# Kernel optimization log

Measured on AMD Instinct MI355X. Metric: run time of the kernel, lower is better.

## Reference

```python
import jax, jax.numpy as jnp
from jax import lax

D_MODEL = 1024
BATCH = 1
SEQ = 16384
DEPTH = 2
DEC_BATCH = 128
DEC_SEQ = 8
PAST_LEN = 16384

N_A_LAYERS = DEPTH // 2
N_B_LAYERS = DEPTH - N_A_LAYERS
HEAD_DIM = 64
POOL_W = (3 * D_MODEL) // 4
POOL_WINDOWS = (2, 4, 8, 16)
POOL_GROUPS = len(POOL_WINDOWS)
POOL_GW = POOL_W // POOL_GROUPS
POOL_PAD = max(POOL_WINDOWS) - 1
N_Q_HEADS = POOL_W // HEAD_DIM
N_KV_HEADS = 4
GROUP = N_Q_HEADS // N_KV_HEADS
SWA_W = N_Q_HEADS * HEAD_DIM
KV_W = N_KV_HEADS * HEAD_DIM
WINDOW = 128
BLOCK = WINDOW
N_MEM = 256
MEM_HEADS = 4
MEM_W = MEM_HEADS * HEAD_DIM
ROT_DIM = HEAD_DIM // 4
ROPE_THETA = 500000.0
EPS = 1e-6


def rms_norm(x, g):
    xf = x.astype(jnp.float32)
    y = xf * lax.rsqrt(jnp.mean(xf * xf, axis=-1, keepdims=True) + EPS)
    return (y * g.astype(jnp.float32)).astype(x.dtype)


def rope_partial(x, pos):
    half = ROT_DIM // 2
    inv = ROPE_THETA ** (-jnp.arange(half, dtype=jnp.float32) * 2.0 / ROT_DIM)
    ang = pos.astype(jnp.float32)[:, None] * inv[None, :]
    cos = jnp.cos(ang)[:, None, :]
    sin = jnp.sin(ang)[:, None, :]
    xf = x.astype(jnp.float32)
    x1, x2, rest = xf[..., :half], xf[..., half:ROT_DIM], xf[..., ROT_DIM:]
    out = jnp.concatenate([x1 * cos - x2 * sin, x2 * cos + x1 * sin, rest], axis=-1)
    return out.astype(x.dtype)


def pool_mixer(u_ext, pos, mix_w, scale):
    T = u_ext.shape[1] - POOL_PAD
    uf = u_ext.astype(jnp.float32)
    cs = jnp.concatenate([jnp.zeros_like(uf[:, :1]), jnp.cumsum(uf, axis=1)], axis=1)
    u_new = uf[:, POOL_PAD:]
    outs = []
    for g, w in enumerate(POOL_WINDOWS):
        sl = slice(g * POOL_GW, (g + 1) * POOL_GW)
        win = cs[:, POOL_PAD + 1:POOL_PAD + 1 + T, sl] - cs[:, POOL_PAD + 1 - w:POOL_PAD + 1 - w + T, sl]
        cnt = jnp.minimum(pos + 1, w).astype(jnp.float32)[None, :, None]
        d = win / cnt - u_new[:, :, sl]
        outs.append(jnp.einsum('btc,cd->btd', d, mix_w[g].astype(jnp.float32)))
    y = jnp.concatenate(outs, axis=-1) * scale.astype(jnp.float32)
    return y.astype(u_ext.dtype)


def memory_kv(mem, g, w, k_gain):
    B, M, _ = mem.shape
    k, v = jnp.split(rms_norm(mem, g) @ w, [MEM_W], axis=-1)
    k = rms_norm(k.reshape(B, M, MEM_HEADS, HEAD_DIM), k_gain)
    return k, v.reshape(B, M, MEM_HEADS, HEAD_DIM)


def memory_branch(qm, gm, q_gain, mk, mv):
    B, T, _ = qm.shape
    q = rms_norm(qm.reshape(B, T, MEM_HEADS, HEAD_DIM), q_gain)
    s = jnp.einsum('bthd,bmhd->bhtm', q.astype(jnp.float32), mk.astype(jnp.float32)) * HEAD_DIM ** -0.5
    p = jax.nn.softmax(s, axis=-1)
    o = jnp.einsum('bhtm,bmhd->bthd', p, mv.astype(jnp.float32)).astype(qm.dtype)
    return o.reshape(B, T, MEM_W) * jax.nn.silu(gm)


def sink_softmax(s, mask, sinks):
    s = jnp.where(mask, s, -jnp.inf)
    sk = sinks.astype(jnp.float32).reshape(N_KV_HEADS, GROUP, 1, 1)
    m = jnp.maximum(jnp.max(s, axis=-1, keepdims=True), sk)
    p = jnp.exp(s - m)
    return p / (jnp.sum(p, axis=-1, keepdims=True) + jnp.exp(sk - m))


def swa_banded(q, k, v, sinks):
    B, S = q.shape[:2]
    nb = S // BLOCK
    qb = q.reshape(B, nb, BLOCK, N_KV_HEADS, GROUP, HEAD_DIM).astype(jnp.float32)

    def band(t):
        tb = t.reshape(B, nb, BLOCK, N_KV_HEADS, HEAD_DIM).astype(jnp.float32)
        prev = jnp.concatenate([jnp.zeros_like(tb[:, :1]), tb[:, :-1]], axis=1)
        return jnp.concatenate([prev, tb], axis=2)

    kk, vv = band(k), band(v)
    s = jnp.einsum('bnqhgd,bnkhd->bnhgqk', qb, kk) * HEAD_DIM ** -0.5
    qpos = jnp.arange(BLOCK)
    kpos = jnp.arange(2 * BLOCK) - BLOCK
    diff = qpos[:, None] - kpos[None, :]
    blk = jnp.arange(nb)[:, None, None] * BLOCK
    mask = (diff >= 0) & (diff < WINDOW) & (blk + kpos[None, None, :] >= 0)
    p = sink_softmax(s, mask[None, :, None, None], sinks)
    o = jnp.einsum('bnhgqk,bnkhd->bnqhgd', p, vv)
    return o.reshape(B, S, SWA_W).astype(q.dtype)


def swa_window(q, k_all, v_all, q_pos, k_pos, sinks):
    B, T = q.shape[:2]
    qg = q.reshape(B, T, N_KV_HEADS, GROUP, HEAD_DIM).astype(jnp.float32)
    s = jnp.einsum('bqhgd,bkhd->bhgqk', qg, k_all.astype(jnp.float32)) * HEAD_DIM ** -0.5
    diff = q_pos[:, None] - k_pos[None, :]
    mask = (diff >= 0) & (diff < WINDOW)
    p = sink_softmax(s, mask, sinks)
    o = jnp.einsum('bhgqk,bkhd->bqhgd', p, v_all.astype(jnp.float32))
    return o.reshape(B, T, SWA_W).astype(q.dtype)


def forward(x, pos, pool_prefix, swa_past_k, swa_past_v, mem_k, mem_v,
            norm_a, w_in_a, pool_mix_w, pool_scale, w_out_a, kv_norm, w_kv, k_norm,
            norm_b, w_in_b, q_norm, sinks, w_out_b, mem_q_norm):
    B, T, _ = x.shape
    new_pool = []
    for i in range(N_A_LAYERS):
        z = rms_norm(x, norm_a[i]) @ w_in_a[i]
        u, gp, qm, gm = jnp.split(z, [POOL_W, 2 * POOL_W, 2 * POOL_W + MEM_W], axis=-1)
        u_ext = jnp.concatenate([pool_prefix[i].astype(u.dtype), u], axis=1)
        yp = pool_mixer(u_ext, pos, pool_mix_w[i], pool_scale[i]) * jax.nn.silu(gp)
        ym = memory_branch(qm, gm, mem_q_norm[i], mem_k[i], mem_v[i])
        x = x + jnp.concatenate([yp, ym], axis=-1) @ w_out_a[i]
        new_pool.append(u_ext[:, -POOL_PAD:])
    k, v = jnp.split(rms_norm(x, kv_norm) @ w_kv, [KV_W], axis=-1)
    k = rope_partial(rms_norm(k.reshape(B, T, N_KV_HEADS, HEAD_DIM), k_norm), pos)
    v = v.reshape(B, T, N_KV_HEADS, HEAD_DIM)
    if swa_past_k is None:
        keep = min(WINDOW, T)
        new_k, new_v = k[:, -keep:], v[:, -keep:]
    else:
        L = swa_past_k.shape[1]
        k_all = jnp.concatenate([swa_past_k.astype(k.dtype), k], axis=1)
        v_all = jnp.concatenate([swa_past_v.astype(v.dtype), v], axis=1)
        k_pos = pos[0] - L + jnp.arange(L + T)
        new_k, new_v = k_all[:, -L:], v_all[:, -L:]
    for j in range(N_B_LAYERS):
        li = N_A_LAYERS + j
        z = rms_norm(x, norm_b[j]) @ w_in_b[j]
        q, gq, qm, gm = jnp.split(z, [SWA_W, 2 * SWA_W, 2 * SWA_W + MEM_W], axis=-1)
        q = rope_partial(rms_norm(q.reshape(B, T, N_Q_HEADS, HEAD_DIM), q_norm[j]), pos)
        if swa_past_k is None:
            o = swa_banded(q, k, v, sinks[j])
        else:
            o = swa_window(q, k_all, v_all, pos, k_pos, sinks[j])
        ys = o * jax.nn.silu(gq)
        ym = memory_branch(qm, gm, mem_q_norm[li], mem_k[li], mem_v[li])
        x = x + jnp.concatenate([ys, ym], axis=-1) @ w_out_b[j]
    return x, jnp.stack(new_pool), new_k, new_v


def setup_inputs(seed: int = 0) -> dict:
    key = jax.random.key(seed)
    ks = jax.random.split(key, 26)
    f32 = jnp.float32

    def nrm(k, shape, scale=1.0):
        return jax.random.normal(k, shape, f32) * scale

    def gain(k, shape):
        return 1.0 + 0.02 * jax.random.normal(k, shape, f32)

    w_buf = min(WINDOW, PAST_LEN)
    return {
        "x_prompt": nrm(ks[0], (BATCH, SEQ, D_MODEL)),
        "x_sample": nrm(ks[1], (DEC_BATCH, DEC_SEQ, D_MODEL)),
        "state_pool": nrm(ks[2], (N_A_LAYERS, DEC_BATCH, POOL_PAD, POOL_W)),
        "cache_swa_k": nrm(ks[3], (DEC_BATCH, w_buf, N_KV_HEADS, HEAD_DIM)),
        "cache_swa_v": nrm(ks[4], (DEC_BATCH, w_buf, N_KV_HEADS, HEAD_DIM)),
        "cache_mem_k": nrm(ks[5], (DEPTH, DEC_BATCH, N_MEM, MEM_HEADS, HEAD_DIM)),
        "cache_mem_v": nrm(ks[6], (DEPTH, DEC_BATCH, N_MEM, MEM_HEADS, HEAD_DIM)),
        "mem_prompt": nrm(ks[7], (BATCH, N_MEM, D_MODEL)),
        "norm_a": gain(ks[8], (N_A_LAYERS, D_MODEL)),
        "w_in_a": nrm(ks[9], (N_A_LAYERS, D_MODEL, 2 * POOL_W + 2 * MEM_W), D_MODEL ** -0.5),
        "pool_mix_w": nrm(ks[10], (N_A_LAYERS, POOL_GROUPS, POOL_GW, POOL_GW), POOL_GW ** -0.5),
        "pool_scale": 1.0 + 0.1 * jax.random.normal(ks[11], (N_A_LAYERS, POOL_W), f32),
        "w_out_a": nrm(ks[12], (N_A_LAYERS, POOL_W + MEM_W, D_MODEL), (POOL_W + MEM_W) ** -0.5),
        "kv_norm": gain(ks[13], (D_MODEL,)),
        "w_kv": nrm(ks[14], (D_MODEL, 2 * KV_W), D_MODEL ** -0.5),
        "k_norm": gain(ks[15], (HEAD_DIM,)),
        "norm_b": gain(ks[16], (N_B_LAYERS, D_MODEL)),
        "w_in_b": nrm(ks[17], (N_B_LAYERS, D_MODEL, 2 * SWA_W + 2 * MEM_W), D_MODEL ** -0.5),
        "q_norm": gain(ks[18], (N_B_LAYERS, HEAD_DIM)),
        "sinks": nrm(ks[19], (N_B_LAYERS, N_Q_HEADS), 1.0),
        "w_out_b": nrm(ks[20], (N_B_LAYERS, SWA_W + MEM_W, D_MODEL), (SWA_W + MEM_W) ** -0.5),
        "mem_norm": gain(ks[21], (DEPTH, D_MODEL)),
        "w_mem_kv": nrm(ks[22], (DEPTH, D_MODEL, 2 * MEM_W), D_MODEL ** -0.5),
        "mem_q_norm": gain(ks[23], (DEPTH, HEAD_DIM)),
        "mem_k_norm": gain(ks[24], (DEPTH, HEAD_DIM)),
    }


def reference(x_prompt, x_sample, state_pool, cache_swa_k, cache_swa_v, cache_mem_k, cache_mem_v, mem_prompt,
              norm_a, w_in_a, pool_mix_w, pool_scale, w_out_a, kv_norm, w_kv, k_norm,
              norm_b, w_in_b, q_norm, sinks, w_out_b, mem_norm, w_mem_kv, mem_q_norm, mem_k_norm):
    mk_list, mv_list = [], []
    for l in range(DEPTH):
        mk, mv = memory_kv(mem_prompt, mem_norm[l], w_mem_kv[l], mem_k_norm[l])
        mk_list.append(mk)
        mv_list.append(mv)
    mem_k_prompt = jnp.stack(mk_list)
    mem_v_prompt = jnp.stack(mv_list)

    weights = (norm_a, w_in_a, pool_mix_w, pool_scale, w_out_a, kv_norm, w_kv, k_norm,
               norm_b, w_in_b, q_norm, sinks, w_out_b, mem_q_norm)

    bp, s_len, _ = x_prompt.shape
    pool_zero = jnp.zeros((N_A_LAYERS, bp, POOL_PAD, POOL_W), x_prompt.dtype)
    y_prompt, pool_p, swa_k_p, swa_v_p = forward(
        x_prompt, jnp.arange(s_len), pool_zero, None, None, mem_k_prompt, mem_v_prompt, *weights)

    pos_s = PAST_LEN + jnp.arange(x_sample.shape[1])
    y_sample, pool_s, swa_k_s, swa_v_s = forward(
        x_sample, pos_s, state_pool, cache_swa_k, cache_swa_v, cache_mem_k, cache_mem_v, *weights)

    return (y_prompt, y_sample, pool_p, pool_s, swa_k_p, swa_v_p, swa_k_s, swa_v_s, mem_k_prompt, mem_v_prompt)
```

## Files before the change

### kernel.hip

```cpp
#include <hip/hip_runtime.h>
#include <hip/hip_cooperative_groups.h>
#include <cstdio>
#include <cmath>
namespace cg = cooperative_groups;

#ifndef MULTI_LAUNCH
#define MULTI_LAUNCH 0
#endif

typedef unsigned short bf16;
typedef short bf16x8 __attribute__((ext_vector_type(8)));
typedef short s16x4 __attribute__((ext_vector_type(4)));
typedef float f32x16 __attribute__((ext_vector_type(16)));
typedef float f32x4 __attribute__((ext_vector_type(4)));
typedef unsigned u32x4 __attribute__((ext_vector_type(4)));
typedef unsigned u32x2 __attribute__((ext_vector_type(2)));
#define DI __device__ __forceinline__
#define MFMA32(a, b, c) __builtin_amdgcn_mfma_f32_32x32x16_bf16((a), (b), (c), 0, 0, 0)

constexpr int NTOK = 17408, NPR = 16384, DM = 1024;
constexpr float EPS = 1e-6f;
constexpr float LOG2E = 1.4426950408889634f;
constexpr size_t O_Y = 0, O_POOLP = 17825792, O_POOLS = 17837312, O_SKP = 19311872, O_SVP = 19344640,
                 O_SKS = 19377408, O_SVS = 23571712, O_MKP = 27766016, O_MVP = 27897088;
// ... 448 lines not shown
        const u32x2 gg = *(const u32x2*)(gate + d0);
        u32x2 ov = {pack2(o[dt][4 * g4] * inv * bflo(gg[0]), o[dt][4 * g4 + 1] * inv * bfhi(gg[0])),
                    pack2(o[dt][4 * g4 + 2] * inv * bflo(gg[1]), o[dt][4 * g4 + 3] * inv * bfhi(gg[1]))};
        *(u32x2*)(dst + d0) = ov;
      }
  }
}
DI void attn_store_rows(const f32x16 (&o)[2], float l, int lane, char* slab, bf16* dst0, const bf16* gate0, int ldg) {
  const int r = lane & 31, h = lane >> 5;
  const float lt = l + __shfl_xor(l, 32);
  const float inv = 1.f / lt;
#pragma unroll
  for (int dt = 0; dt < 2; ++dt)
#pragma unroll
    for (int g4 = 0; g4 < 4; ++g4) {
      const int d0 = dt * 32 + g4 * 8 + 4 * h;
      u32x2 ov = {pack2(o[dt][4 * g4] * inv, o[dt][4 * g4 + 1] * inv), pack2(o[dt][4 * g4 + 2] * inv, o[dt][4 * g4 + 3] * inv)};
      *(u32x2*)(slab + r * 144 + d0 * 2) = ov;
    }
  asm volatile("s_waitcnt lgkmcnt(0)" ::: "memory");
#pragma unroll
  for (int i = 0; i < 4; ++i) {
    const int row = i * 8 + (lane >> 3), c8 = lane & 7;
    const u32x4 t = *(const u32x4*)(slab + row * 144 + c8 * 16);
    const u32x4 g = *(const u32x4*)(gate0 + (size_t)row * ldg + c8 * 8);
    u32x4 ov;
#pragma unroll
    for (int e = 0; e < 4; ++e) ov[e] = pack2(bflo(t[e]) * bflo(g[e]), bfhi(t[e]) * bfhi(g[e]));
    *(u32x4*)(dst0 + (size_t)row * 1024 + c8 * 8) = ov;
  }
  asm volatile("s_waitcnt lgkmcnt(0)" ::: "memory");
}
DI void load_q(bf16x8 (&qf)[4], const bf16* qrow, int h) {
#pragma unroll
  for (int ks = 0; ks < 4; ++ks) qf[ks] = *(const bf16x8*)(qrow + ks * 16 + 8 * h);
}
template <int NROWS>
DI void stage_bf16(char* img, const bf16* src, int ld, bool vimg, int zero_below) {
  const int tid = threadIdx.x;
#pragma unroll
  for (int i = 0; i < NROWS / 64; ++i) {
    const int id = tid + 512 * i, row = id >> 3, kc = id & 7;
    u32x4 t = {0u, 0u, 0u, 0u};
    if (row >= zero_below) t = *(const u32x4*)(src + (ptrdiff_t)row * ld + kc * 8);
    const int sw = vimg ? (kc ^ (((row >> 1) & 1) << 2)) : (kc ^ ((row >> 1) & 7));
    *(u32x4*)(img + row * 128 + (sw << 4)) = t;
  }
}

DI void mem_attn_prompt(const Params& p, int layer, int unit, char* smem) {
  const int tt = unit >> 2, hh = unit & 3;
  const int lane = threadIdx.x & 63, w = threadIdx.x >> 6, r = lane & 31, h = lane >> 5;
  const int ldz = layer ? 2560 : 2048, qcol = layer ? 2048 : 1536, gcol = layer ? 2304 : 1792;
  char* kimg = smem; char* vimg = smem + 32768;
  stage_bf16<256>(kimg, p.mkb + (size_t)layer * 65536 + hh * 64, 256, false, 0);
  stage_bf16<256>(vimg, p.mkb + 131072 + (size_t)layer * 65536 + hh * 64, 256, true, 0);
  const int tok = tt * 256 + w * 32 + r;
  bf16x8 qf[4];
  load_q(qf, p.z + (size_t)tok * ldz + qcol + hh * 64, h);
  __syncthreads();
  float m = -1e30f, l = 0.f;
  f32x16 o[2];
#pragma unroll
  for (int dt = 0; dt < 2; ++dt)
#pragma unroll
    for (int i = 0; i < 16; ++i) o[dt][i] = 0.f;
#pragma unroll 1
  for (int c = 0; c < 4; ++c) attn_chunk<false>(qf, kimg + c * 8192, vimg + c * 8192, m, l, o, lane, 0, 63);
  {
    const int tok0 = tt * 256 + w * 32;
    attn_store_rows(o, l, lane, smem + 98304 + w * 4608, p.act + (size_t)tok0 * 1024 + 768 + hh * 64, p.z + (size_t)tok0 * ldz + gcol + hh * 64, ldz);
  }
  __syncthreads();
}
DI void swa_prompt(const Params& p, int unit, char* smem) {
  const int n = unit >> 2, kvh = unit & 3;
  const int lane = threadIdx.x & 63, w = threadIdx.x >> 6, r = lane & 31, h = lane >> 5;
  char* kimg = smem; char* vimg = smem + 49152;
  const bf16* kv0 = p.z + (ptrdiff_t)(n * 256 - 128) * 2560 + kvh * 64;
  const int zb = n == 0 ? 128 : 0;
  stage_bf16<384>(kimg, kv0, 2560, false, zb);
  stage_bf16<384>(vimg, kv0 + 256, 2560, true, zb);
  __syncthreads();
  const int t = w * 32 + r, tok = n * 256 + t;
  const int klo = (n == 0 && t + 1 < 128) ? 128 : t + 1, khi = t + 128;
  const int c0 = (32 * w + 1) >> 6, c1 = (32 * w + 159) >> 6;
#pragma unroll 1
  for (int g = 0; g < 3; ++g) {
    const int head = kvh * 3 + g;
    bf16x8 qf[4];
    load_q(qf, p.z + (size_t)tok * 2560 + 512 + head * 64, h);
    float m = p.sinks[head] * LOG2E, l = h == 0 ? 1.f : 0.f;
    f32x16 o[2];
#pragma unroll
    for (int dt = 0; dt < 2; ++dt)
#pragma unroll
      for (int i = 0; i < 16; ++i) o[dt][i] = 0.f;
#pragma unroll 1
    for (int c = c0; c <= c1; ++c) attn_chunk<true>(qf, kimg + c * 8192, vimg + c * 8192, m, l, o, lane, klo - 64 * c, khi - 64 * c);
    attn_store_rows(o, l, lane, smem + 98304 + w * 4608, p.act + (size_t)(n * 256 + w * 32) * 1024 + head * 64, p.z + (size_t)(n * 256 + w * 32) * 2560 + 1280 + head * 64, 2560);
  }
  __syncthreads();
}
template <bool SWA>
DI void stage_wave_kv(char* kimg, char* vimg, const float* ksrc, const float* vsrc, int key0, int nvalid, const bf16* extra, int nextra, int head,
                      float* kcopy, float* vcopy, int lane) {
  f32x4 ka[8], kb[8], va[8], vb[8];
#pragma unroll
  for (int i = 0; i < 8; ++i) {
    const int id = lane + 64 * i, key = id >> 3, kc = id & 7, kk = key0 + key;
    ka[i] = kb[i] = va[i] = vb[i] = (f32x4){0.f, 0.f, 0.f, 0.f};
    if (kk < nvalid) {
      const size_t o = (size_t)kk * 256 + head * 64 + kc * 8;
      ka[i] = *(const f32x4*)(ksrc + o); kb[i] = *(const f32x4*)(ksrc + o + 4);
      va[i] = *(const f32x4*)(vsrc + o); vb[i] = *(const f32x4*)(vsrc + o + 4);
    } else if (SWA && kk - nvalid < nextra) {
      const bf16* e = extra + (size_t)(kk - nvalid) * 2560 + head * 64 + kc * 8;
      ka[i] = __builtin_bit_cast(f32x4, *(const u32x4*)e); va[i] = __builtin_bit_cast(f32x4, *(const u32x4*)(e + 256));
    }
  }
#pragma unroll
  for (int i = 0; i < 8; ++i) {
    const int id = lane + 64 * i, key = id >> 3, kc = id & 7, kk = key0 + key;
    u32x4 tk = __builtin_bit_cast(u32x4, ka[i]), tv = __builtin_bit_cast(u32x4, va[i]);
    if (kk < nvalid) {
      if (SWA && kk >= 8) {
        const size_t o = (size_t)(kk - 8) * 256 + head * 64 + kc * 8;
        *(f32x4*)(kcopy + o) = ka[i]; *(f32x4*)(kcopy + o + 4) = kb[i];
        *(f32x4*)(vcopy + o) = va[i]; *(f32x4*)(vcopy + o + 4) = vb[i];
      }
      tk = (u32x4){pack2(ka[i][0], ka[i][1]), pack2(ka[i][2], ka[i][3]), pack2(kb[i][0], kb[i][1]), pack2(kb[i][2], kb[i][3])};
      tv = (u32x4){pack2(va[i][0], va[i][1]), pack2(va[i][2], va[i][3]), pack2(vb[i][0], vb[i][1]), pack2(vb[i][2], vb[i][3])};
    }
    *(u32x4*)(kimg + key * 128 + ((kc ^ ((key >> 1) & 7)) << 4)) = tk;
    *(u32x4*)(vimg + key * 128 + ((kc ^ (((key >> 1) & 1) << 2)) << 4)) = tv;
  }
}
template <bool SWA>
DI void decode_unit(const Params& p, int layer, int unit, char* smem) {
  const int tid = threadIdx.x, lane = tid & 63, w = tid >> 6, r = lane & 31, h = lane >> 5;
  const int b = unit >> 1, hd = (unit & 1) * 2 + (w >> 2), c = w & 3;
  const int ldz = (SWA || layer) ? 2560 : 2048;
  char* kimg = smem + w * 16384; char* vimg = kimg + 8192;
  const int t = r & 7, g = SWA ? ((r >> 3) > 2 ? 2 : (r >> 3)) : 0;
  const int qhead = SWA ? hd * 3 + g : hd;
  const int qcol = SWA ? 512 : (layer ? 2048 : 1536);
  const int tok = NPR + b * 8 + t;
  bf16x8 qf[4];
  load_q(qf, p.z + (size_t)tok * ldz + qcol + qhead * 64, h);
  const bool active = SWA ? (c < 3) : true;
  if (active) {
    if (SWA) {
      const bf16* knew = p.z + (size_t)(NPR + b * 8) * 2560;
      stage_wave_kv<true>(kimg, vimg, p.cswk + (size_t)b * 32768, p.cswv + (size_t)b * 32768, c * 64, 128, knew, 8, hd,
                          p.out + O_SKS + (size_t)b * 32768, p.out + O_SVS + (size_t)b * 32768, lane);
    } else {
      stage_wave_kv<false>(kimg, vimg, p.cmk + ((size_t)layer * 128 + b) * 65536, p.cmv + ((size_t)layer * 128 + b) * 65536, c * 64, 256, nullptr, 0, hd,
                           nullptr, nullptr, lane);
    }
  }
  __syncthreads();
  float m = -1e30f, l = 0.f;
  if (SWA && c == 0) { m = p.sinks[qhead] * LOG2E; l = h == 0 ? 1.f : 0.f; }
  f32x16 o[2];
#pragma unroll
  for (int dt = 0; dt < 2; ++dt)
#pragma unroll
    for (int i = 0; i < 16; ++i) o[dt][i] = 0.f;
  if (active) attn_chunk<SWA>(qf, kimg, vimg, m, l, o, lane, SWA ? t + 1 - 64 * c : 0, SWA ? t + 128 - 64 * c : 63);
  __syncthreads();
  float* R = (float*)(smem + w * 16384);
  const float lt = l + __shfl_xor(l, 32);
#pragma unroll
  for (int dt = 0; dt < 2; ++dt)
#pragma unroll
    for (int i = 0; i < 16; ++i) R[(dt * 32 + crow(i, h)) * 32 + r] = o[dt][i];
  if (h == 0) { R[2048 + r] = m; R[2080 + r] = lt; }
  __syncthreads();
  const int head2 = tid >> 8, slot = (tid & 255) >> 3, dg = tid & 7;
  if (slot < (SWA ? 24 : 8)) {
    float mc[4], lc[4], M = -1e30f;
#pragma unroll
    for (int cc = 0; cc < 4; ++cc) {
      const float* Rc = (const float*)(smem + (head2 * 4 + cc) * 16384);
      mc[cc] = Rc[2048 + slot]; lc[cc] = Rc[2080 + slot];
      M = fmaxf(M, mc[cc]);
    }
    float L = 0.f, a8[8];
#pragma unroll
    for (int e = 0; e < 8; ++e) a8[e] = 0.f;
#pragma unroll
    for (int cc = 0; cc < 4; ++cc) {
      const float* Rc = (const float*)(smem + (head2 * 4 + cc) * 16384);
      const float wgt = __builtin_amdgcn_exp2f(mc[cc] - M);
      L += wgt * lc[cc];
#pragma unroll
      for (int e = 0; e < 8; ++e) a8[e] += wgt * Rc[(dg * 8 + e) * 32 + slot];
    }
    const float inv = 1.f / L;
    const int hd2 = (unit & 1) * 2 + head2, t2 = slot & 7, g2 = slot >> 3;
    const int tok2 = NPR + b * 8 + t2;
    const int ocol = SWA ? (hd2 * 3 + g2) * 64 : 768 + hd2 * 64;
    const int gcol = SWA ? 1280 + (hd2 * 3 + g2) * 64 : (layer ? 2304 : 1792) + hd2 * 64;
    const u32x4 gg = *(const u32x4*)(p.z + (size_t)tok2 * ldz + gcol + dg * 8);
    u32x4 ov;
#pragma unroll
    for (int e = 0; e < 4; ++e) ov[e] = pack2(a8[2 * e] * inv * bflo(gg[e]), a8[2 * e + 1] * inv * bfhi(gg[e]));
    *(u32x4*)(p.act + (size_t)tok2 * 1024 + ocol + dg * 8) = ov;
  }
  __syncthreads();
}
template <int W>
DI void pool_d_item(const Params& p, int tok, int c0, bf16* __restrict__ dbuf) {
  const bf16* __restrict__ zz = p.z;
  float a[8];
#pragma unroll
  for (int j = 0; j < 8; ++j) a[j] = 0.f;
  u32x4 u0 = {0u, 0u, 0u, 0u};
  float cnt;
  if (tok < NPR) {
    const int nr = tok + 1 < W ? tok + 1 : W;
    cnt = (float)nr;
    u32x4 t[W];
#pragma unroll
    for (int j = 0; j < W; ++j) { const int rr = tok - j < 0 ? 0 : tok - j; t[j] = *(const u32x4*)(zz + (size_t)rr * 2048 + c0); }
    u0 = t[0];
#pragma unroll
    for (int j = 0; j < W; ++j) {
      const float vm = j < nr ? 1.f : 0.f;
#pragma unroll
      for (int e = 0; e < 4; ++e) { a[2 * e] += vm * bflo(t[j][e]); a[2 * e + 1] += vm * bfhi(t[j][e]); }
    }
  } else {
    const int s = tok - NPR, b = s >> 3, t8 = s & 7;
    cnt = (float)W;
    u0 = *(const u32x4*)(zz + (size_t)tok * 2048 + c0);
#pragma unroll
    for (int j = 0; j < W; ++j) {
      const int tt = t8 - j;
      if (tt >= 0) {
        const u32x4 t = *(const u32x4*)(zz + (size_t)(tok - j) * 2048 + c0);
#pragma unroll
        for (int e = 0; e < 4; ++e) { a[2 * e] += bflo(t[e]); a[2 * e + 1] += bfhi(t[e]); }
      } else {
        const float* sp = p.state_pool + (size_t)(b * 15 + 15 + tt) * 768 + c0;
        const f32x4 x0 = *(const f32x4*)sp, x1 = *(const f32x4*)(sp + 4);
        a[0] += x0[0]; a[1] += x0[1]; a[2] += x0[2]; a[3] += x0[3]; a[4] += x1[0]; a[5] += x1[1]; a[6] += x1[2]; a[7] += x1[3];
      }
    }
  }
  const float ic = 1.f / cnt;
  u32x4 o;
#pragma unroll
  for (int e = 0; e < 4; ++e) o[e] = pack2(a[2 * e] * ic - bflo(u0[e]), a[2 * e + 1] * ic - bfhi(u0[e]));
  *(u32x4*)(dbuf + (size_t)tok * 768 + c0) = o;
}

DI void transpose_tile(const float* src, int K, int N, const float* gain, bf16* dst, int tile, char* smem, bool valid) {
  const int tid = threadIdx.x & 255;
  float* T = (float*)(smem + (threadIdx.x >> 8) * 16640);
  const int ntn = N >> 6, k0 = (tile / ntn) << 6, n0 = (tile % ntn) << 6;
  const int c4 = tid & 15, ri = tid >> 4;
  if (valid) {
#pragma unroll
    for (int i = 0; i < 4; ++i) {
      const int k = ri + 16 * i;
      f32x4 t = *(const f32x4*)(src + (size_t)(k0 + k) * N + n0 + c4 * 4);
      const float gsc = gain ? gain[k0 + k] : 1.f;
      T[k * 65 + c4 * 4] = t[0] * gsc; T[k * 65 + c4 * 4 + 1] = t[1] * gsc; T[k * 65 + c4 * 4 + 2] = t[2] * gsc; T[k * 65 + c4 * 4 + 3] = t[3] * gsc;
    }
  }
  __syncthreads();
  const int k8 = tid & 7, nn = tid >> 3;
  if (valid) {
#pragma unroll
    for (int i = 0; i < 2; ++i) {
      const int n = nn + 32 * i;
      const float* tp = T + (k8 * 8) * 65 + n;
      u32x4 o = {pack2(tp[0], tp[65]), pack2(tp[130], tp[195]), pack2(tp[260], tp[325]), pack2(tp[390], tp[455])};
      *(u32x4*)(dst + (size_t)(n0 + n) * K + k0 + k8 * 8) = o;
    }
  }
  __syncthreads();
}
DI void row_prep(const float* src, bf16* dst, float* rstd, int lane) {
  float ss = 0.f;
  f32x4 t[4];
#pragma unroll
  for (int i = 0; i < 4; ++i) { t[i] = *(const f32x4*)(src + i * 256 + lane * 4); ss += t[i][0] * t[i][0] + t[i][1] * t[i][1] + t[i][2] * t[i][2] + t[i][3] * t[i][3]; }
#pragma unroll
  for (int o = 32; o > 0; o >>= 1) ss += __shfl_xor(ss, o);
#pragma unroll
  for (int i = 0; i < 4; ++i) { u32x2 ov = {pack2(t[i][0], t[i][1]), pack2(t[i][2], t[i][3])}; *(u32x2*)(dst + i * 256 + lane * 4) = ov; }
  if (lane == 0) *rstd = rsqrtf(ss * (1.f / 1024.f) + EPS);
}

#define XB_TMO      128
#define XB_XCNT(j)  (256  + 64 * (j))
#define XB_XSUB(j)  (1280 + 64 * (j))
#define XB_XGEN(j)  (2304 + 64 * (j))
#define XB_TOP      3328
#define XB_TOPGEN   3392
#define XCD_BAR_WORDS 3456
#define XB_SPIN_CAP (1u << 18)
#define LAS __attribute__((address_space(3)))
DI unsigned xb_ld(unsigned* p) { return __hip_atomic_load(p, __ATOMIC_RELAXED, __HIP_MEMORY_SCOPE_AGENT); }
DI unsigned xb_add(unsigned* p, unsigned v) { return __hip_atomic_fetch_add(p, v, __ATOMIC_RELAXED, __HIP_MEMORY_SCOPE_AGENT); }
DI unsigned xb_xcc_id() { return (unsigned)__builtin_amdgcn_s_getreg((3 << 11) | 20) & 0xFu; }
#define XB_SPIN(cond, bar) do { unsigned _sp = 0; while (cond) { __builtin_amdgcn_s_sleep(1); \
    if ((++_sp & 255u) == 0u) { if (xb_ld(&(bar)[XB_TMO])) break; if (_sp > XB_SPIN_CAP) { atomicAdd(&(bar)[XB_TMO], 1u); break; } } } } while (0)
struct XcdBarrier { unsigned* bar; unsigned x; volatile LAS unsigned* st; };
DI XcdBarrier xcd_barrier_post(unsigned* bar, volatile LAS unsigned* st) {
  XcdBarrier b; b.bar = bar; b.x = xb_xcc_id(); b.st = st;
  if (threadIdx.x == 0) st[2] = xb_add(&bar[XB_XCNT(b.x)], 1u);
  return b;
}
DI void xcd_barrier_complete(unsigned* bar, unsigned x, unsigned& nloc, unsigned& nx) {
  const unsigned G = gridDim.x * gridDim.y * gridDim.z;
  unsigned sum, cnt, mine, sp = 0u;
  for (;;) {
    sum = 0u; cnt = 0u; mine = 0u;
#pragma unroll
    for (unsigned j = 0; j < 16; ++j) { const unsigned c = xb_ld(&bar[XB_XCNT(j)]); sum += c; cnt += (c > 0u) ? 1u : 0u; mine = (j == x) ? c : mine; }
    if (sum == G) break;
    __builtin_amdgcn_s_sleep(1);
    if ((++sp & 255u) == 0u) { if (xb_ld(&bar[XB_TMO])) break; if (sp > XB_SPIN_CAP) { atomicAdd(&bar[XB_TMO], 1u); break; } }
  }
  nloc = mine > 0u ? mine : 1u; nx = cnt > 0u ? cnt : 1u;
}
DI void xcd_barrier(const XcdBarrier& b) {
  asm volatile("s_waitcnt vmcnt(0)" ::: "memory");
  __syncthreads();
  if (threadIdx.x == 0) {
    unsigned* bar = b.bar;
    __builtin_amdgcn_s_waitcnt(0);
    unsigned nloc = b.st[0], nx = b.st[1];
    if (nloc == 0u) { xcd_barrier_complete(bar, b.x, nloc, nx); b.st[0] = nloc; b.st[1] = nx; }
    const unsigned old = xb_add(&bar[XB_XSUB(b.x)], 1u);
    const unsigned gen = old / nloc;
    if (old + 1u == (gen + 1u) * nloc) {
      __builtin_amdgcn_fence(__ATOMIC_RELEASE, "agent");
      asm volatile("s_waitcnt vmcnt(0)" ::: "memory");
      const unsigned og = xb_add(&bar[XB_TOP], 1u);
      const unsigned tg = og / nx;
      if (og + 1u == (tg + 1u) * nx) xb_add(&bar[XB_TOPGEN], 1u);
      else XB_SPIN(xb_ld(&bar[XB_TOPGEN]) == tg, bar);
      __builtin_amdgcn_fence(__ATOMIC_ACQUIRE, "agent");
      xb_add(&bar[XB_XGEN(b.x)], 1u);
      asm volatile("s_waitcnt vmcnt(0)" ::: "memory");
    } else {
      XB_SPIN(xb_ld(&bar[XB_XGEN(b.x)]) == gen, bar);
      __builtin_amdgcn_fence(__ATOMIC_ACQUIRE, "agent");
      asm volatile("s_waitcnt vmcnt(0)" ::: "memory");
    }
  }
  __syncthreads();
}

template <int PH>
DI void run_phase(const Params& p, char* smem, int vbid) {
  const int bid = blockIdx.x, nb = gridDim.x, tid = threadIdx.x, NT = 512;
  if constexpr (PH == 0) {
    {
      const int lane = tid & 63, w = tid >> 6;
#pragma unroll 1
      for (int u = bid; u < (NTOK + 256) / 16; u += nb) {
        const int row0 = u * 16 + w * 2;
        f32x4 t[2][4];
        const float* src[2]; bf16* dst[2]; float* rs[2];
#pragma unroll
        for (int q = 0; q < 2; ++q) {
          const int row = row0 + q;
          if (row < NTOK) { src[q] = xrow(p, row); dst[q] = p.xb + (size_t)row * 1024; rs[q] = p.rstd_a + row; }
          else { src[q] = p.memp + (size_t)(row - NTOK) * 1024; dst[q] = p.memb + (size_t)(row - NTOK) * 1024; rs[q] = p.rstd_mem + (row - NTOK); }
#pragma unroll
          for (int i = 0; i < 4; ++i) t[q][i] = *(const f32x4*)(src[q] + i * 256 + lane * 4);
        }
#pragma unroll
        for (int q = 0; q < 2; ++q) {
          float ss = 0.f;
#pragma unroll
          for (int i = 0; i < 4; ++i) ss += t[q][i][0] * t[q][i][0] + t[q][i][1] * t[q][i][1] + t[q][i][2] * t[q][i][2] + t[q][i][3] * t[q][i][3];
#pragma unroll
          for (int o = 32; o > 0; o >>= 1) ss += __shfl_xor(ss, o);
#pragma unroll
          for (int i = 0; i < 4; ++i) { u32x2 ov = {pack2(t[q][i][0], t[q][i][1]), pack2(t[q][i][2], t[q][i][3])}; *(u32x2*)(dst[q] + i * 256 + lane * 4) = ov; }
          if (lane == 0) *rs[q] = rsqrtf(ss * (1.f / 1024.f) + EPS);
        }
      }
    }
#pragma unroll 1
    for (int u = bid; u < 978; u += nb) {
      int t = u * 2 + (tid >> 8);
      const float* src; const float* gain = nullptr; bf16* dst; int K = 1024, N = 1024;
      if (t < 512) { src = p.w_in_a; N = 2048; gain = p.norm_a; dst = p.Wt_in_a; }
      else if ((t -= 512) < 256) { src = p.w_out_a; dst = p.Wt_out_a; }
      else if ((t -= 256) < 128) { src = p.w_kv; N = 512; gain = p.kv_norm; dst = p.Wt_kvb; }
      else if ((t -= 128) < 512) { src = p.w_in_b; N = 2048; gain = p.norm_b; dst = p.Wt_kvb + 512 * 1024; }
      else if ((t -= 512) < 256) { src = p.w_out_b; dst = p.Wt_out_b; }
      else if ((t -= 256) < 256) { const int l = t >> 7; t &= 127; src = p.w_mem_kv + (size_t)l * 1024 * 512; N = 512; gain = p.mem_norm + l * 1024; dst = p.Wt_mem + (size_t)l * 512 * 1024; }
      else { t -= 256; const int g = t / 9; t %= 9; src = p.pool_mix_w + (size_t)g * 192 * 192; K = 192; N = 192; dst = p.Wt_pool + (size_t)g * 192 * 768 + g * 192; }
      if (K == 192) {
        const int ltid = tid & 255;
        float* T = (float*)(smem + (tid >> 8) * 16640);
        const int k0 = (t / 3) << 6, n0 = (t % 3) << 6, c4 = ltid & 15, ri = ltid >> 4;
#pragma unroll
        for (int i = 0; i < 4; ++i) {
          const int k = ri + 16 * i;
          f32x4 x = *(const f32x4*)(src + (size_t)(k0 + k) * 192 + n0 + c4 * 4);
          T[k * 65 + c4 * 4] = x[0]; T[k * 65 + c4 * 4 + 1] = x[1]; T[k * 65 + c4 * 4 + 2] = x[2]; T[k * 65 + c4 * 4 + 3] = x[3];
        }
      }
      if (K != 192) transpose_tile(src, K, N, gain, dst, t, smem, true);
      else {
        __syncthreads();
        const int ltid = tid & 255, k8 = ltid & 7, nn = ltid >> 3;
        const float* T = (const float*)(smem + (tid >> 8) * 16640);
        const int k0 = (t / 3) << 6, n0 = (t % 3) << 6;
#pragma unroll
        for (int i = 0; i < 2; ++i) {
          const int n = nn + 32 * i;
          const float* tp = T + (k8 * 8) * 65 + n;
          u32x4 o = {pack2(tp[0], tp[65]), pack2(tp[130], tp[195]), pack2(tp[260], tp[325]), pack2(tp[390], tp[455])};
          *(u32x4*)(dst + (size_t)(n0 + n) * 768 + k0 + k8 * 8) = o;
        }
        __syncthreads();
      }
    }
    for (int i = bid * NT + tid; i < 768 * 96; i += nb * NT) {
      const int n = i / 96, k8 = i % 96;
      if (n / 192 != k8 / 24) { u32x4 zz = {0u, 0u, 0u, 0u}; *(u32x4*)(p.Wt_pool + (size_t)n * 768 + k8 * 8) = zz; }
    }
    for (int i = bid * NT + tid; i < NTOK; i += nb * NT) p.ssq1[i] = 0.f;
    for (int i = bid * NT + tid; i < 128 * 7 * 192; i += nb * NT) {
      const int b = i / (7 * 192), rem = i % (7 * 192);
      *(f32x4*)(p.out + O_POOLS + (size_t)b * 15 * 768 + rem * 4) = *(const f32x4*)(p.state_pool + (size_t)b * 15 * 768 + 8 * 768 + rem * 4);
    }
  } else if constexpr (PH == 1) {
    gemm_phase(p.xb, 1024, p.Wt_in_a, 1024, 16, 68, 8, smem, EpiInA{p}, vbid);
#pragma unroll 1
    for (int v = nb - 1 - ((nb & 255) == 0 ? ((vbid & 31) * (nb >> 5) + (vbid >> 5)) : vbid); v < 16; v += nb) gemm_tile<128, 128>(p.memb, 1024, p.Wt_mem, 1024, 16, (v >> 3) * 128, (v & 7) * 128, smem, EpiMemKV{p});
  } else if constexpr (PH == 2) {
#pragma unroll 1
    for (int u = bid; u < 256; u += nb) mem_attn_prompt(p, 0, u, smem);
    {
      bf16* dbuf = p.dbuf;
      const int lane = tid & 63, gw = bid * 8 + (tid >> 6), nw = nb * 8;
#pragma unroll 1
      for (int it = gw; it < (NTOK / 8) * 4; it += nw) {
        const int tg = it >> 2, g = it & 3;
        const int tok = tg * 8 + (lane >> 3), c0 = g * 192 + (lane & 7) * 8;
        if (g == 0) { pool_d_item<2>(p, tok, c0, dbuf); pool_d_item<2>(p, tok, c0 + 64, dbuf); pool_d_item<2>(p, tok, c0 + 128, dbuf); }
        else if (g == 1) { pool_d_item<4>(p, tok, c0, dbuf); pool_d_item<4>(p, tok, c0 + 64, dbuf); pool_d_item<4>(p, tok, c0 + 128, dbuf); }
        else if (g == 2) { pool_d_item<8>(p, tok, c0, dbuf); pool_d_item<8>(p, tok, c0 + 64, dbuf); pool_d_item<8>(p, tok, c0 + 128, dbuf); }
        else { pool_d_item<16>(p, tok, c0, dbuf); pool_d_item<16>(p, tok, c0 + 64, dbuf); pool_d_item<16>(p, tok, c0 + 128, dbuf); }
      }
    }
  } else if constexpr (PH == 3) {
    const int vb = vbid, NG = 68 * 3;
    if (nb >= NG + 32) {
      if (vb < NG) {
        const int mt = vb / 3, nt = vb % 3;
        gemm_tile<256, 256>(p.dbuf + nt * 192, 768, p.Wt_pool + nt * 192, 768, 6, mt * 256, nt * 256, smem, EpiPool{p});
      } else {
#pragma unroll 1
        for (int u = vb - NG; u < 256; u += nb - NG) decode_unit<false>(p, 0, u, smem);
      }
    } else {
#pragma unroll 1
      for (int u = vb; u < NG; u += nb) {
        const int mt = u / 3, nt = u % 3;
        gemm_tile<256, 256>(p.dbuf + nt * 192, 768, p.Wt_pool + nt * 192, 768, 6, mt * 256, nt * 256, smem, EpiPool{p});
      }
#pragma unroll 1
      for (int u = bid; u < 256; u += nb) decode_unit<false>(p, 0, u, smem);
    }
  } else if constexpr (PH == 4) {
    gemm_phase(p.act, 1024, p.Wt_out_a, 1024, 16, 68, 4, smem, EpiOutA{p}, vbid);
  } else if constexpr (PH == 5) {
    gemm_phase(p.xb, 1024, p.Wt_kvb, 1024, 16, 68, 10, smem, EpiKVB{p}, vbid);
  } else if constexpr (PH == 6) {
#pragma unroll 1
    for (int u = bid; u < 256; u += nb) swa_prompt(p, u, smem);
#pragma unroll 1
    for (int u = bid; u < 256; u += nb) mem_attn_prompt(p, 1, u, smem);
#pragma unroll 1
    for (int u = bid; u < 256; u += nb) decode_unit<true>(p, 1, u, smem);
#pragma unroll 1
    for (int u = bid; u < 256; u += nb) decode_unit<false>(p, 1, u, smem);
  } else if constexpr (PH == 7) {
    gemm_phase(p.act, 1024, p.Wt_out_b, 1024, 16, 68, 4, smem, EpiOutB{p}, vbid);
  }
}

#if MULTI_LAUNCH
template <int PH>
__global__ void __launch_bounds__(512) phase_kernel(Params p) {
  __shared__ __attribute__((aligned(1024))) char smem[135168];
  run_phase<PH>(p, smem, blockIdx.x);
}
#else
__global__ void __launch_bounds__(512) yoco_megakernel(Params p) {
  __shared__ __attribute__((aligned(1024))) char smem[135168];
  __shared__ uint4 xb_words;
  if (threadIdx.x == 0) xb_words = make_uint4(0u, 0u, 0u, 0u);
  __syncthreads();
  XcdBarrier xb = xcd_barrier_post(p.bar, (volatile LAS unsigned*)&xb_words);
  run_phase<0>(p, smem, blockIdx.x); xcd_barrier(xb);
  if (threadIdx.x == 0) {
    const unsigned per = gridDim.x >> 3;
    bool even = (gridDim.x & 7u) == 0u;
    for (unsigned j = 0; j < 16; ++j) { const unsigned c = xb_ld(&p.bar[XB_XCNT(j)]); even = even && (j < 8 ? c == per : c == 0u); }
    const unsigned rank = ((volatile LAS unsigned*)&xb_words)[2];
    ((volatile LAS unsigned*)&xb_words)[3] = even ? xb.x * per + rank : blockIdx.x;
  }
  __syncthreads();
  const int vbid = (int)((volatile LAS unsigned*)&xb_words)[3];
  run_phase<1>(p, smem, vbid); xcd_barrier(xb);
  run_phase<2>(p, smem, vbid); xcd_barrier(xb);
  run_phase<3>(p, smem, vbid); xcd_barrier(xb);
  run_phase<4>(p, smem, vbid); xcd_barrier(xb);
  run_phase<5>(p, smem, vbid); xcd_barrier(xb);
  run_phase<6>(p, smem, vbid); xcd_barrier(xb);
  run_phase<7>(p, smem, vbid);
}
#endif

extern "C" void kernel_launch(void* const* d_in, const int* in_sizes, int n_in, void* d_out, int out_size, void* d_ws, size_t ws_size, hipStream_t stream) {
  Params p{};
  const float* const* in = (const float* const*)d_in;
  p.xp = in[0]; p.xs = in[1]; p.state_pool = in[2]; p.cswk = in[3]; p.cswv = in[4]; p.cmk = in[5]; p.cmv = in[6]; p.memp = in[7];
  p.norm_a = in[8]; p.w_in_a = in[9]; p.pool_mix_w = in[10]; p.pool_scale = in[11]; p.w_out_a = in[12]; p.kv_norm = in[13]; p.w_kv = in[14];
  p.k_norm = in[15]; p.norm_b = in[16]; p.w_in_b = in[17]; p.q_norm = in[18]; p.sinks = in[19]; p.w_out_b = in[20]; p.mem_norm = in[21];
  p.w_mem_kv = in[22]; p.mem_q_norm = in[23]; p.mem_k_norm = in[24];
  p.out = (float*)d_out;
  char* ws = (char*)d_ws;
  size_t off = 0;
  auto take = [&](size_t bytes) { char* r = ws + off; off += (bytes + 255) & ~(size_t)255; return r; };
  p.Wt_in_a = (bf16*)take((size_t)2048 * 1024 * 2);
  p.Wt_out_a = (bf16*)take((size_t)1024 * 1024 * 2);
  p.Wt_kvb = (bf16*)take((size_t)2560 * 1024 * 2);
  p.Wt_out_b = (bf16*)take((size_t)1024 * 1024 * 2);
  p.Wt_mem = (bf16*)take((size_t)1024 * 1024 * 2);
  p.Wt_pool = (bf16*)take((size_t)768 * 768 * 2);
  p.memb = (bf16*)take((size_t)256 * 1024 * 2);
  p.mkb = (bf16*)take((size_t)4 * 256 * 256 * 2);
  p.rstd_a = (float*)take((size_t)NTOK * 4);
  p.rstd_mem = (float*)take(256 * 4);
  p.ssq1 = (float*)take((size_t)NTOK * 4);
  p.bar = (unsigned*)take((size_t)XCD_BAR_WORDS * 4);
  p.xb = (bf16*)take((size_t)NTOK * 1024 * 2);
  p.act = (bf16*)take((size_t)NTOK * 1024 * 2);
  p.dbuf = (bf16*)take((size_t)NTOK * 768 * 2);
  p.z = (bf16*)take((size_t)NTOK * 2560 * 2);
  for (int i = 0; i < 8; ++i) p.rope_inv[i] = powf(500000.0f, -(float)i / 8.0f);
#if MULTI_LAUNCH
  const int grid = 256;
  phase_kernel<0><<<grid, 512, 0, stream>>>(p);
  phase_kernel<1><<<grid, 512, 0, stream>>>(p);
  phase_kernel<2><<<grid, 512, 0, stream>>>(p);
  phase_kernel<3><<<grid, 512, 0, stream>>>(p);
  phase_kernel<4><<<grid, 512, 0, stream>>>(p);
  phase_kernel<5><<<grid, 512, 0, stream>>>(p);
  phase_kernel<6><<<grid, 512, 0, stream>>>(p);
  phase_kernel<7><<<grid, 512, 0, stream>>>(p);
#else
  static int grid_blocks = 0;
  if (!grid_blocks) {
    int dev = 0, cus = 0, per_cu = 0;
    hipGetDevice(&dev);
    hipDeviceGetAttribute(&cus, hipDeviceAttributeMultiprocessorCount, dev);
    (void)hipOccupancyMaxActiveBlocksPerMultiprocessor(&per_cu, yoco_megakernel, 512, 0);
    if (per_cu > 1) per_cu = 1;
    grid_blocks = cus * per_cu;
  }
  (void)hipMemsetAsync(p.bar, 0, (size_t)XCD_BAR_WORDS * 4, stream);
  void* args[] = {&p};
  hipError_t e = hipLaunchCooperativeKernel((void*)yoco_megakernel, dim3(grid_blocks), dim3(512), args, 0, stream);
  if (e != hipSuccess) fprintf(stderr, "cooperative launch failed: %s (grid %d)\n", hipGetErrorString(e), grid_blocks);
#endif
}
```

Measured before the change: 614.2 us.

## Overlap out_a GEMM tail with KV-B GEMM via flag instead of barrier

When the grid is 256 blocks, phase 4 now has each block compute exactly one 256x256 output-projection tile. The remaining 16 row-tiles (the last 64 rows, 68 total) move into phase 5, where blocks 192-255 each compute a 128x128 piece and then bump a global counter. The KV-B GEMM tiles in the last row block (u>=640), which depend on those rows, spin until the counter reaches 64. This evens out the tail imbalance of the two GEMM phases instead of leaving most blocks idle at the grid barrier. The cost is extra spin-wait synchronisation and uneven per-block work in phase 5.

```diff
diff --git a/kernel.hip b/kernel.hip
--- a/kernel.hip
+++ b/kernel.hip
@@ -774,6 +774,8 @@
 #define XB_TOP      3328
 #define XB_TOPGEN   3392
 #define XCD_BAR_WORDS 3456
+#define XB_FLAG 3520
+#define XB_ALL_WORDS 3584
 #define XB_SPIN_CAP (1u << 18)
 #define LAS __attribute__((address_space(3)))
 DI unsigned xb_ld(unsigned* p) { return __hip_atomic_load(p, __ATOMIC_RELAXED, __HIP_MEMORY_SCOPE_AGENT); }
@@ -948,9 +950,42 @@
       for (int u = bid; u < 256; u += nb) decode_unit<false>(p, 0, u, smem);
     }
   } else if constexpr (PH == 4) {
-    gemm_phase(p.act, 1024, p.Wt_out_a, 1024, 16, 68, 4, smem, EpiOutA{p}, vbid);
+    if (nb == 256) {
+      const int u = vbid;
+      gemm_tile<256, 256>(p.act, 1024, p.Wt_out_a, 1024, 16, (u >> 2) * 256, (u & 3) * 256, smem, EpiOutA{p});
+    } else {
+      gemm_phase(p.act, 1024, p.Wt_out_a, 1024, 16, 68, 4, smem, EpiOutA{p}, vbid);
+    }
   } else if constexpr (PH == 5) {
-    gemm_phase(p.xb, 1024, p.Wt_kvb, 1024, 16, 68, 10, smem, EpiKVB{p}, vbid);
+    if (nb == 256) {
+      if (vbid >= 192) {
+        const int sidx = vbid - 192, u4 = 256 + (sidx >> 2), q = sidx & 3;
+        gemm_tile<128, 128>(p.act, 1024, p.Wt_out_a, 1024, 16, (u4 >> 2) * 256 + (q >> 1) * 128, (u4 & 3) * 256 + (q & 1) * 128, smem, EpiOutA{p});
+        asm volatile("s_waitcnt vmcnt(0)" ::: "memory");
+        __syncthreads();
+        if (tid == 0) {
+          __builtin_amdgcn_fence(__ATOMIC_RELEASE, "agent");
+          asm volatile("s_waitcnt vmcnt(0)" ::: "memory");
+          (void)xb_add(&p.bar[XB_FLAG], 1u);
+        }
+      }
+#pragma unroll 1
+      for (int u = vbid; u < 680; u += nb) {
+        int mt = u / 10;
+        const int nt = u % 10;
+        if (u >= 640) {
+          if (tid == 0) {
+            XB_SPIN(xb_ld(&p.bar[XB_FLAG]) < 64u, p.bar);
+            __builtin_amdgcn_fence(__ATOMIC_ACQUIRE, "agent");
+            asm volatile("s_waitcnt vmcnt(0)" ::: "memory");
+          }
+          __syncthreads();
+        }
+        gemm_tile<256, 256>(p.xb, 1024, p.Wt_kvb, 1024, 16, mt * 256, nt * 256, smem, EpiKVB{p});
+      }
+    } else {
+      gemm_phase(p.xb, 1024, p.Wt_kvb, 1024, 16, 68, 10, smem, EpiKVB{p}, vbid);
+    }
   } else if constexpr (PH == 6) {
 #pragma unroll 1
     for (int u = bid; u < 256; u += nb) swa_prompt(p, u, smem);
@@ -1020,7 +1055,7 @@
   p.rstd_a = (float*)take((size_t)NTOK * 4);
   p.rstd_mem = (float*)take(256 * 4);
   p.ssq1 = (float*)take((size_t)NTOK * 4);
-  p.bar = (unsigned*)take((size_t)XCD_BAR_WORDS * 4);
+  p.bar = (unsigned*)take((size_t)XB_ALL_WORDS * 4);
   p.xb = (bf16*)take((size_t)NTOK * 1024 * 2);
   p.act = (bf16*)take((size_t)NTOK * 1024 * 2);
   p.dbuf = (bf16*)take((size_t)NTOK * 768 * 2);
@@ -1046,7 +1081,7 @@
     if (per_cu > 1) per_cu = 1;
     grid_blocks = cus * per_cu;
   }
-  (void)hipMemsetAsync(p.bar, 0, (size_t)XCD_BAR_WORDS * 4, stream);
+  (void)hipMemsetAsync(p.bar, 0, (size_t)XB_ALL_WORDS * 4, stream);
   void* args[] = {&p};
   hipError_t e = hipLaunchCooperativeKernel((void*)yoco_megakernel, dim3(grid_blocks), dim3(512), args, 0, stream);
   if (e != hipSuccess) fprintf(stderr, "cooperative launch failed: %s (grid %d)\n", hipGetErrorString(e), grid_blocks);
```

Result: faster. 601.2 us (-2.1%).
